# Optimization experiments

Measured on AMD Instinct MI355X. Metric: run time of the kernel, lower is better.

## Reference

```python
"""Hybrid decoder trunk: Griffin RG-LRU layers followed by stick-breaking attention layers that share one YOCO-style K/V.

Inputs: x (BATCH, SEQ, D_MODEL) float32 plus learned parameters (see setup_inputs).
Output: (BATCH, SEQ, D_MODEL).

Per layer (macaron): x += 1/2 SwiGLU(RMSNorm(x)); x += Mixer(RMSNorm(x)); x += 1/2 SwiGLU(RMSNorm(x)).
Layers 0..N_A-1 use the Griffin recurrent block (GeLU gate branch x [conv4 -> RG-LRU] branch).
The residual stream after the last RG-LRU layer is normed and projected ONCE to keys/values
(per-head RMS-normed keys) that every later stick-breaking layer attends to with its own queries.
"""
import jax, jax.numpy as jnp
from jax import lax

D_MODEL = 1024
BATCH = 4
SEQ = 4096
DEPTH = 2

N_A = DEPTH // 2
N_B = DEPTH - N_A
D_FF = 2816
LRU_WIDTH = D_MODEL
LRU_BLOCKS = 4
LRU_BW = LRU_WIDTH // LRU_BLOCKS
CONV_W = 4
LRU_C = 8.0
N_HEADS = 16
HEAD_DIM = 64
D_ATTN = N_HEADS * HEAD_DIM
Q_BLOCK = 128
EPS = 1e-6


def rms_norm(x, gain):
    xf = x.astype(jnp.float32)
    y = xf * lax.rsqrt(jnp.mean(xf * xf, axis=-1, keepdims=True) + EPS)
    return (y * gain.astype(jnp.float32)).astype(x.dtype)


def swiglu(h, w13, w2):
    gate, up = jnp.split(h @ w13, 2, axis=-1)
    return (jax.nn.silu(gate) * up) @ w2


def causal_depthwise_conv(x, w, b):
    S = x.shape[1]
    xp = jnp.pad(x, ((0, 0), (CONV_W - 1, 0), (0, 0)))
    y = b
    for k in range(CONV_W):
        y = y + w[k] * xp[:, k:k + S]
    return y


def block_diag_linear(x, w, b):
    Bt, S, _ = x.shape
    xb = x.reshape(Bt, S, LRU_BLOCKS, LRU_BW)
    y = jnp.einsum('bsnc,ncd->bsnd', xb, w).reshape(Bt, S, LRU_WIDTH)
    return y + b


def linear_recurrence(a, u):
    def step(h, au):
        a_t, u_t = au
        h = a_t * h + u_t
        return h, h
    h0 = jnp.zeros((a.shape[0], a.shape[2]), jnp.float32)
    _, hs = lax.scan(step, h0, (jnp.swapaxes(a, 0, 1), jnp.swapaxes(u, 0, 1)))
    return jnp.swapaxes(hs, 0, 1)


def rglru_block(h, w_in, conv_w, conv_b, w_r, b_r, w_i, b_i, lam, w_out):
    gate_br, rec = jnp.split(h @ w_in, 2, axis=-1)
    gate_br = jax.nn.gelu(gate_br)
    xc = causal_depthwise_conv(rec, conv_w, conv_b)
    r = jax.nn.sigmoid(block_diag_linear(xc, w_r, b_r))
    i = jax.nn.sigmoid(block_diag_linear(xc, w_i, b_i))
    log_a = -LRU_C * r.astype(jnp.float32) * jax.nn.softplus(-lam.astype(jnp.float32))
    a = jnp.exp(log_a)
    mult = jnp.sqrt(-jnp.expm1(2.0 * log_a))
    u = mult * (i * xc).astype(jnp.float32)
    hs = linear_recurrence(a, u)
    y = hs.astype(h.dtype) * gate_br
    return y @ w_out


def heads(t):
    Bt, S, _ = t.shape
    return t.reshape(Bt, S, N_HEADS, HEAD_DIM).transpose(0, 2, 1, 3)


def shared_kv(x, kv_gain, w_kv, k_gain):
    hkv = rms_norm(x, kv_gain)
    k, v = jnp.split(hkv @ w_kv, 2, axis=-1)
    k = rms_norm(heads(k), k_gain)
    return k, heads(v)


def stick_breaking_attention(q, k, v):
    S = q.shape[2]
    scale = HEAD_DIM ** -0.5
    outs = []
    for blk in range(S // Q_BLOCK):
        q0 = blk * Q_BLOCK
        end = q0 + Q_BLOCK
        z = jnp.einsum('bhqd,bhkd->bhqk', q[:, :, q0:end], k[:, :, :end]).astype(jnp.float32) * scale
        t_pos = q0 + jnp.arange(Q_BLOCK)[:, None]
        s_pos = jnp.arange(end)[None, :]
        mask = s_pos < t_pos
        log_stay = jnp.where(mask, -jax.nn.softplus(z), 0.0)
        stay_after = lax.cumsum(log_stay, axis=3, reverse=True) - log_stay
        log_w = jax.nn.log_sigmoid(z) + stay_after
        w = jnp.where(mask, jnp.exp(log_w), 0.0)
        o = jnp.einsum('bhqk,bhkd->bhqd', w, v[:, :, :end].astype(jnp.float32))
        outs.append(o.astype(v.dtype))
    return jnp.concatenate(outs, axis=2)


def stick_breaking_block(h, k, v, w_q, q_gain, w_o):
    q = rms_norm(heads(h @ w_q), q_gain)
    o = stick_breaking_attention(q, k, v)
    Bt, _, S, _ = o.shape
    o = o.transpose(0, 2, 1, 3).reshape(Bt, S, D_ATTN)
    return o @ w_o


def setup_inputs(seed: int = 0) -> dict:
    key = jax.random.key(seed)
    keys = jax.random.split(key, 32)
    counter = [0]
    f32 = jnp.float32

    def nk():
        k = keys[counter[0]]
        counter[0] += 1
        return k

    def w(shape, fan_in, scale=1.0):
        return jax.random.normal(nk(), shape, f32) * (scale * fan_in ** -0.5)

    def gain(shape):
        return 1.0 + 0.02 * jax.random.normal(nk(), shape, f32)

    def bias(shape):
        return 0.02 * jax.random.normal(nk(), shape, f32)

    a0 = jax.random.uniform(nk(), (N_A, LRU_WIDTH), f32, 0.9, 0.999)
    return {
        "x": jax.random.normal(nk(), (BATCH, SEQ, D_MODEL), f32),
        "ffn1_norm": gain((DEPTH, D_MODEL)),
        "ffn1_w13": w((DEPTH, D_MODEL, 2 * D_FF), D_MODEL),
        "ffn1_w2": w((DEPTH, D_FF, D_MODEL), D_FF, 0.5),
        "mix_norm": gain((DEPTH, D_MODEL)),
        "a_w_in": w((N_A, D_MODEL, 2 * LRU_WIDTH), D_MODEL),
        "a_conv_w": w((N_A, CONV_W, LRU_WIDTH), CONV_W),
        "a_conv_b": bias((N_A, LRU_WIDTH)),
        "a_w_r": w((N_A, LRU_BLOCKS, LRU_BW, LRU_BW), LRU_BW),
        "a_b_r": bias((N_A, LRU_WIDTH)),
        "a_w_i": w((N_A, LRU_BLOCKS, LRU_BW, LRU_BW), LRU_BW),
        "a_b_i": bias((N_A, LRU_WIDTH)),
        "a_lambda": jnp.log(a0) - jnp.log1p(-a0),
        "a_w_out": w((N_A, LRU_WIDTH, D_MODEL), LRU_WIDTH),
        "kv_norm": gain((D_MODEL,)),
        "w_kv": w((D_MODEL, 2 * D_ATTN), D_MODEL),
        "k_norm": gain((HEAD_DIM,)),
        "b_w_q": w((N_B, D_MODEL, D_ATTN), D_MODEL),
        "q_norm": gain((N_B, HEAD_DIM)),
        "b_w_o": w((N_B, D_ATTN, D_MODEL), D_ATTN),
        "ffn2_norm": gain((DEPTH, D_MODEL)),
        "ffn2_w13": w((DEPTH, D_MODEL, 2 * D_FF), D_MODEL),
        "ffn2_w2": w((DEPTH, D_FF, D_MODEL), D_FF, 0.5),
    }


def reference(x, ffn1_norm, ffn1_w13, ffn1_w2, mix_norm, a_w_in, a_conv_w, a_conv_b,
              a_w_r, a_b_r, a_w_i, a_b_i, a_lambda, a_w_out, kv_norm, w_kv, k_norm,
              b_w_q, q_norm, b_w_o, ffn2_norm, ffn2_w13, ffn2_w2):
    k_shared = None
    v_shared = None
    for l in range(DEPTH):
        if l == N_A:
            k_shared, v_shared = shared_kv(x, kv_norm, w_kv, k_norm)
        x = x + 0.5 * swiglu(rms_norm(x, ffn1_norm[l]), ffn1_w13[l], ffn1_w2[l])
        h = rms_norm(x, mix_norm[l])
        if l < N_A:
            x = x + rglru_block(h, a_w_in[l], a_conv_w[l], a_conv_b[l], a_w_r[l], a_b_r[l],
                                a_w_i[l], a_b_i[l], a_lambda[l], a_w_out[l])
        else:
            j = l - N_A
            x = x + stick_breaking_block(h, k_shared, v_shared, b_w_q[j], q_norm[j], b_w_o[j])
        x = x + 0.5 * swiglu(rms_norm(x, ffn2_norm[l]), ffn2_w13[l], ffn2_w2[l])
    return x
```

## Files before the change

kernel.hip:

```cpp
#include <hip/hip_runtime.h>
#include <hip/hip_cooperative_groups.h>
#include <cstdio>
#include <cstdint>
#include <cmath>
namespace cg = cooperative_groups;

#ifndef MK_COOP
#define MK_COOP 1
#endif

#define LAS __attribute__((address_space(3)))
typedef unsigned short bf16_t;
typedef short bf16x8 __attribute__((ext_vector_type(8)));
typedef float f32x4 __attribute__((ext_vector_type(4)));
typedef float f32x2 __attribute__((ext_vector_type(2)));
typedef float f32x16 __attribute__((ext_vector_type(16)));
typedef unsigned u32x4 __attribute__((ext_vector_type(4)));
typedef unsigned u32x2 __attribute__((ext_vector_type(2)));

constexpr int BATCH = 4, SEQ = 4096, D = 1024, FF = 2816, NH = 16, HD = 64;
constexpr int M = BATCH * SEQ;
constexpr float EPS = 1e-6f;
constexpr float LOG2E = 1.4426950408889634f, LN2 = 0.6931471805599453f;

constexpr size_t MiB = 1u << 20, KiB = 1u << 10;
constexpr size_t WS_SS = 64 * KiB;
constexpr size_t WS_SP8 = 32 * KiB;
constexpr size_t WS_HL = 1 * MiB, WS_PC = 2 * MiB;
constexpr size_t SZ_W13 = (size_t)2 * FF * D * 2, SZ_W2 = (size_t)D * FF * 2;
constexpr size_t WS_WA13 = 4 * MiB, WS_WA2 = WS_WA13 + SZ_W13;
constexpr size_t WS_WB13 = WS_WA2 + SZ_W2, WS_WB2 = WS_WB13 + SZ_W13;
constexpr size_t WS_WKV = WS_WB2 + SZ_W2, WS_WC13 = WS_WKV + 4 * MiB, WS_WC2 = WS_WC13 + SZ_W13;
constexpr size_t WS_WIN = WS_WC2 + SZ_W2, WS_WRI = WS_WIN + 4 * MiB, WS_WOUT = WS_WRI + 1 * MiB, WS_WQ = WS_WOUT + 2 * MiB, WS_WO = WS_WQ + 2 * MiB;
constexpr size_t WS_XB = 69 * MiB;
constexpr size_t WS_ACT = 101 * MiB;
constexpr size_t WS_K = 189 * MiB, WS_VT = 221 * MiB, WS_END = 253 * MiB;
constexpr size_t WS_GB = WS_ACT, WS_U = WS_ACT + 32 * MiB, WS_REC = WS_ACT + 64 * MiB;
constexpr size_t WS_Y = WS_ACT + 96 * MiB;
constexpr size_t WS_Q = WS_ACT, WS_O = WS_ACT + 32 * MiB;
static_assert(WS_WO + 2 * MiB <= WS_XB && WS_REC + 64 * MiB <= WS_END, "ws map");

__device__ __forceinline__ unsigned cvt_pk_bf16(float lo, float hi) {
    typedef __bf16 bf16x2_t __attribute__((ext_vector_type(2)));
    f32x2 v = {lo, hi}; bf16x2_t b = __builtin_convertvector(v, bf16x2_t); return __builtin_bit_cast(unsigned, b);
}
__device__ __forceinline__ float bf_lo(unsigned w) { return __uint_as_float(w << 16); }
__device__ __forceinline__ float bf_hi(unsigned w) { return __uint_as_float(w & 0xffff0000u); }
__device__ __forceinline__ float sigm(float x) { return __builtin_amdgcn_rcpf(1.0f + __builtin_amdgcn_exp2f(-x * LOG2E)); }
__device__ __forceinline__ float gelu_tanh(float x) { return x * sigm(1.5957691216057308f * (x + 0.044715f * x * x * x)); }
__device__ __forceinline__ float wave_sum(float v) {
#pragma unroll
    for (int o = 1; o < 64; o <<= 1) v += __shfl_xor(v, o);
    return v;
}
#define LDS_WAIT() asm volatile("s_waitcnt lgkmcnt(0)" ::: "memory")

namespace pg8 {
constexpr int BM = 256, BK = 64, HALF = 128, HTB = HALF * BK * 2, STAGE_BYTES = 8 * HTB, NXCD = 8, WGM = 4;
__host__ __device__ __forceinline__ int lds_byte(int r, int c) { const int st = (r >> 4) * 2 + (c >> 5), rr = r & 15, cc = c & 31, ob = rr * 64 + cc * 2; return st * 1024 + (ob ^ (((ob >> 9) & 1) << 5)); }
__host__ __device__ __forceinline__ void stage_rc(int b, int& R, int& C) { const int st = b / 1024, sb = b % 1024, swz = sb ^ (((sb >> 9) & 1) << 5); R = (st >> 1) * 16 + swz / 64; C = (st & 1) * 32 + (swz % 64) / 2; }
__host__ __device__ __forceinline__ int perm32(int rho) { const int n = rho >> 4, i = rho & 15; return 8 * (i >> 2) + 4 * n + (i & 3); }

struct Unit { int pm, pn; };
struct Gemm { const bf16_t* A; const bf16_t* Bt; int M, N, K, lda, adiv; };

static_assert((16384 / BM) % WGM == 0, "row panels must fill whole groups");
struct StaticOrder {
    int nM, nN, nwg, G, c;
    __device__ void init(int M_, int N_, int G_, int c_) { nM = M_ / BM; nN = N_ / BM; nwg = nM * nN; G = G_; c = c_; }
    __device__ bool next(int i, Unit& u) const {
        const long L = (long)i * G + c; if (L >= nwg) return false;
        int wgid = (int)L; { const int q = nwg / NXCD, r = nwg % NXCD, xcd = wgid % NXCD, off = wgid / NXCD; wgid = (xcd < r ? xcd * (q + 1) : r * (q + 1) + (xcd - r) * q) + off; }
        const int nig = WGM * nN, gid = wgid / nig, fm = gid * WGM; constexpr int gsz = WGM;
        u.pm = fm + ((wgid % nig) % gsz); u.pn = (wgid % nig) / gsz; return true;
    }
};

template <class Epi, bool ALIGN_EPI>
__device__ __forceinline__ void gemm_phase(LAS unsigned char* lds, const Gemm g, const StaticOrder& S, const Epi& E) {
    const int tid = threadIdx.x, wid = __builtin_amdgcn_readfirstlane(tid >> 6), lane = tid & 63, wr = wid >> 2, wc = wid & 3, fr = lane & 15, fq = lane >> 4;
    const int K = g.K, nt = K / BK, lda = g.lda;
    unsigned voffA[2], voffB[2];
#pragma unroll
    for (int i = 0; i < 2; ++i) { int R, C; stage_rc(tid * 16 + i * 8192, R, C); const int Rb = (R & ~31) + perm32(R & 31);
        voffA[i] = (unsigned)(R * lda + C) * 2u; voffB[i] = (unsigned)(Rb * K + C) * 2u; }
    const size_t kstep = (size_t)(BK * 2);
    const size_t hA = (size_t)HALF * lda * 2, hB = (size_t)HALF * K * 2;
    const size_t tA = 2 * hA, tB = 2 * hB;
    const unsigned ldsw = (unsigned)wid * 1024u;
    const int aoff = lds_byte(wr * 64 + fr, fq * 8), boff = lds_byte(wc * 32 + fr, fq * 8);
#define PG8_SA(b, h) (((b) * 2 + (h)) * HTB)
#define PG8_SB(b, h) ((4 + (b) * 2 + (h)) * HTB)
#define PG8_STAGE(bufoff, gbase, voff) do { _Pragma("unroll") for (int _i = 0; _i < 2; ++_i) \
        __builtin_amdgcn_global_load_lds((const unsigned*)((const char*)(gbase) + (voff)[_i]), (LAS unsigned*)(lds + (bufoff) + ldsw + _i * 8192), 16, 0, 0); } while (0)
#define PG8_LDA(dst, b, h) do { _Pragma("unroll") for (int m = 0; m < 4; ++m) _Pragma("unroll") for (int k = 0; k < 2; ++k) dst[m][k] = *(const LAS bf16x8*)(lds + PG8_SA(b, h) + aoff + m * 2048 + k * 1024); } while (0)
#define PG8_LDB(dst, b, h) do { _Pragma("unroll") for (int n = 0; n < 2; ++n) _Pragma("unroll") for (int k = 0; k < 2; ++k) dst[n][k] = *(const LAS bf16x8*)(lds + PG8_SB(b, h) + boff + n * 2048 + k * 1024); } while (0)
#define PG8_MMA(ai, bj, At, Bt) do { __builtin_amdgcn_s_setprio(1); _Pragma("unroll") for (int m = 0; m < 4; ++m) _Pragma("unroll") for (int n = 0; n < 2; ++n) _Pragma("unroll") for (int k = 0; k < 2; ++k) \
        acc[ai][bj][m][n] = __builtin_amdgcn_mfma_f32_16x16x32_bf16(Bt[n][k], At[m][k], acc[ai][bj][m][n], 0, 0, 0); __builtin_amdgcn_s_setprio(0); } while (0)
#define PG8_WAIT_V(n) asm volatile("s_waitcnt vmcnt(" #n ")" ::: "memory")
#define PG8_WAIT_L(n) asm volatile("s_waitcnt lgkmcnt(" #n ")" ::: "memory")
#define PG8_BAR __builtin_amdgcn_s_barrier()
#define PG8_SCHED __builtin_amdgcn_sched_barrier(0)
#define PG8_ABASE(u) ((const char*)g.A + (size_t)(u).pm * tA + (g.adiv ? (size_t)((u).pn / g.adiv) * K * 2 : (size_t)0))
#define PG8_BBASE(u) ((const char*)g.Bt + (size_t)(u).pn * tB)
    Unit cur, nxt; int ui = 0;
    if (!S.next(0, cur)) return;
    f32x4 acc[2][2][4][2];
#pragma unroll
    for (int a = 0; a < 2; ++a)
#pragma unroll
        for (int b = 0; b < 2; ++b)
#pragma unroll
            for (int m = 0; m < 4; ++m)
#pragma unroll
                for (int n = 0; n < 2; ++n) acc[a][b][m][n] = (f32x4){0.f, 0.f, 0.f, 0.f};
    bf16x8 At[4][2], B0[2][2], B1[2][2];
    const char* cA = PG8_ABASE(cur); const char* cB = PG8_BBASE(cur);
    PG8_STAGE(PG8_SB(0, 0), cB, voffB); PG8_STAGE(PG8_SB(0, 1), cB + hB, voffB); PG8_STAGE(PG8_SA(0, 0), cA, voffA); PG8_STAGE(PG8_SA(0, 1), cA + hA, voffA);
    if (wr == 1) PG8_BAR;
    PG8_WAIT_V(2); PG8_BAR;
    PG8_STAGE(PG8_SB(1, 0), cB + kstep, voffB); PG8_STAGE(PG8_SA(1, 0), cA + kstep, voffA); PG8_STAGE(PG8_SB(1, 1), cB + hB + kstep, voffB);
    PG8_WAIT_V(6); PG8_BAR;
    for (;;) {
        const bool has_next = S.next(ui + 1, nxt);
        const char* nA = has_next ? PG8_ABASE(nxt) : cA; const char* nB = has_next ? PG8_BBASE(nxt) : cB;
#pragma unroll 1
        for (int t = 0; t < nt; t += 2) {
            const bool last = (t == nt - 2);
            const char* a1 = cA + (size_t)(t + 1) * kstep;
            const char* a2 = last ? nA : cA + (size_t)(t + 2) * kstep; const char* b2 = last ? nB : cB + (size_t)(t + 2) * kstep;
            const char* a3 = a2 + kstep; const char* b3 = b2 + kstep;
            PG8_LDB(B0, 0, 0); PG8_LDB(B1, 0, 1); PG8_SCHED; PG8_LDA(At, 0, 0); PG8_STAGE(PG8_SA(1, 1), a1 + hA, voffA);
            PG8_WAIT_V(8); PG8_WAIT_L(0); PG8_BAR; PG8_MMA(0, 0, At, B0); PG8_MMA(0, 1, At, B1); PG8_BAR; PG8_SCHED;
            PG8_LDA(At, 0, 1); PG8_STAGE(PG8_SB(0, 0), b2, voffB); PG8_STAGE(PG8_SB(0, 1), b2 + hB, voffB); PG8_STAGE(PG8_SA(0, 0), a2, voffA);
            PG8_WAIT_V(8); PG8_WAIT_L(0); PG8_BAR; PG8_MMA(1, 0, At, B0); PG8_MMA(1, 1, At, B1); PG8_BAR; PG8_SCHED;
            PG8_LDB(B0, 1, 0); PG8_LDB(B1, 1, 1); PG8_SCHED; PG8_LDA(At, 1, 0); PG8_STAGE(PG8_SA(0, 1), a2 + hA, voffA);
            PG8_WAIT_V(8); PG8_WAIT_L(0); PG8_BAR; PG8_MMA(0, 0, At, B0); PG8_MMA(0, 1, At, B1); PG8_BAR; PG8_SCHED;
            PG8_LDA(At, 1, 1); PG8_STAGE(PG8_SB(1, 0), b3, voffB); PG8_STAGE(PG8_SB(1, 1), b3 + hB, voffB); PG8_STAGE(PG8_SA(1, 0), a3, voffA);
            PG8_WAIT_V(8); PG8_WAIT_L(0); PG8_BAR; PG8_MMA(1, 0, At, B0); PG8_MMA(1, 1, At, B1); PG8_BAR; PG8_SCHED;
        }
        if constexpr (ALIGN_EPI) { if (wr == 0) PG8_BAR; }
        E(acc, cur, wr, wc, fr, fq);
        if (!has_next) break;
#pragma unroll
        for (int a = 0; a < 2; ++a)
#pragma unroll
            for (int b = 0; b < 2; ++b)
#pragma unroll
                for (int m = 0; m < 4; ++m)
#pragma unroll
                    for (int n = 0; n < 2; ++n) acc[a][b][m][n] = (f32x4){0.f, 0.f, 0.f, 0.f};
        cur = nxt; cA = nA; cB = nB; ++ui;
        if constexpr (ALIGN_EPI) { if (wr == 1) PG8_BAR; }
    }
    PG8_WAIT_V(0);
    if constexpr (!ALIGN_EPI) { if (wr == 0) PG8_BAR; }
    PG8_BAR;
#undef PG8_SA
#undef PG8_SB
#undef PG8_STAGE
#undef PG8_LDA
#undef PG8_LDB
#undef PG8_MMA
#undef PG8_WAIT_V
#undef PG8_WAIT_L
#undef PG8_BAR
#undef PG8_SCHED
#undef PG8_ABASE
#undef PG8_BBASE
}

typedef f32x4 Acc[2][2][4][2];
__device__ __forceinline__ float rstd_of(const float* ss, int row) { return 1.0f / sqrtf(ss[row] * (1.0f / D) + EPS); }

__device__ __forceinline__ void rstd8(const float* ss, int rbase, float (&rs)[2][4]) {
    float t[2][4];
#pragma unroll
    for (int ai = 0; ai < 2; ++ai)
#pragma unroll
        for (int m = 0; m < 4; ++m) t[ai][m] = ss[rbase + ai * HALF + m * 16];
#pragma unroll
    for (int ai = 0; ai < 2; ++ai)
#pragma unroll
        for (int m = 0; m < 4; ++m) rs[ai][m] = __builtin_amdgcn_rsqf(t[ai][m] * (1.0f / D) + EPS);
}
__device__ __forceinline__ void epi_swiglu(const Acc& acc, int pm, int pnf, int wr, int wc, int fr, int fq, const float* ss, bf16_t* act) {
    const int col = pnf * 128 + wc * 32 + 8 * fq;
    float rs8[2][4]; rstd8(ss, pm * BM + wr * 64 + fr, rs8);
#pragma unroll
    for (int ai = 0; ai < 2; ++ai)
#pragma unroll
        for (int m = 0; m < 4; ++m) {
            const int row = pm * BM + ai * HALF + wr * 64 + m * 16 + fr; const float rs = rs8[ai][m];
            float o[8];
#pragma unroll
            for (int n = 0; n < 2; ++n)
#pragma unroll
                for (int j = 0; j < 4; ++j) { const float gt = acc[ai][0][m][n][j] * rs, up = acc[ai][1][m][n][j] * rs; o[n * 4 + j] = gt * sigm(gt) * up; }
            u32x4 w; w.x = cvt_pk_bf16(o[0], o[1]); w.y = cvt_pk_bf16(o[2], o[3]); w.z = cvt_pk_bf16(o[4], o[5]); w.w = cvt_pk_bf16(o[6], o[7]);
            __builtin_nontemporal_store(w, (u32x4*)(act + (size_t)row * FF + col));
        }
}
struct EpiSwiglu { const float* ss; bf16_t* act;
    __device__ __forceinline__ void operator()(const Acc& acc, const Unit& u, int wr, int wc, int fr, int fq) const { epi_swiglu(acc, u.pm, u.pn, wr, wc, fr, fq, ss, act); } };

template <bool IN_F32, bool FINAL> struct EpiResid { const float* xin; float* xout; bf16_t* xb; float* ssn; float alpha; LAS float* red;
    __device__ __forceinline__ void operator()(const Acc& acc, const Unit& u, int wr, int wc, int fr, int fq) const {
        const size_t cbase = (size_t)u.pn * BM + wc * 32 + 8 * fq;
#pragma unroll
        for (int ai = 0; ai < 2; ++ai) {
            f32x4 xr[4][2][2];
#pragma unroll
            for (int m = 0; m < 4; ++m)
#pragma unroll
                for (int bj = 0; bj < 2; ++bj) {
                    const size_t off = (size_t)(u.pm * BM + ai * HALF + wr * 64 + m * 16 + fr) * D + cbase + bj * HALF;
                    if (IN_F32) { xr[m][bj][0] = *(const f32x4*)(xin + off); xr[m][bj][1] = *(const f32x4*)(xin + off + 4); }
                    else { const u32x4 xw = *(const u32x4*)(xb + off); xr[m][bj][0] = __builtin_bit_cast(f32x4, xw); }
                }
#pragma unroll
            for (int m = 0; m < 4; ++m) {
                const int row = u.pm * BM + ai * HALF + wr * 64 + m * 16 + fr; float sq = 0.f;
#pragma unroll
                for (int bj = 0; bj < 2; ++bj) {
                    const size_t off = (size_t)row * D + cbase + bj * HALF;
                    f32x4 x0, x1;
                    if (IN_F32) { x0 = xr[m][bj][0]; x1 = xr[m][bj][1]; }
// ... 152 lines not shown
    unsigned sum, cnt, mine, sp = 0u;
    for (;;) {
        sum = 0u; cnt = 0u; mine = 0u;
#pragma unroll
        for (unsigned j = 0; j < 16; ++j) { const unsigned c = xb_ld(&bar[XB_XCNT(j)]); sum += c; cnt += (c > 0u) ? 1u : 0u; mine = (j == x) ? c : mine; }
        if (sum == G) break;
        __builtin_amdgcn_s_sleep(1);
        if ((++sp & 255u) == 0u) { if (xb_ld(&bar[XB_TMO])) break; if (sp > XB_SPIN_CAP) { atomicAdd(&bar[XB_TMO], 1u); break; } }
    }
    nloc = mine > 0u ? mine : 1u; nx = cnt > 0u ? cnt : 1u;
}
__device__ __forceinline__ void xcd_barrier(const XcdBarrier& b) {
    asm volatile("s_waitcnt vmcnt(0)" ::: "memory");
    __syncthreads();
    if (threadIdx.x == 0) {
        unsigned* bar = b.bar;
        __builtin_amdgcn_s_waitcnt(0);
        unsigned nloc = b.st[0], nx = b.st[1];
        if (nloc == 0u) { xcd_barrier_complete(bar, b.x, nloc, nx); b.st[0] = nloc; b.st[1] = nx; }
        const unsigned old = xb_add(&bar[XB_XSUB(b.x)], 1u);
        const unsigned gen = old / nloc;
        if (old + 1u == (gen + 1u) * nloc) {
            __builtin_amdgcn_fence(__ATOMIC_RELEASE, "agent");
            asm volatile("s_waitcnt vmcnt(0)" ::: "memory");
            const unsigned og = xb_add(&bar[XB_TOP], 1u);
            const unsigned tg = og / nx;
            if (og + 1u == (tg + 1u) * nx) xb_add(&bar[XB_TOPGEN], 1u);
            else XB_SPIN(xb_ld(&bar[XB_TOPGEN]) == tg, bar);
            __builtin_amdgcn_fence(__ATOMIC_ACQUIRE, "agent");
            xb_add(&bar[XB_XGEN(b.x)], 1u);
            asm volatile("s_waitcnt vmcnt(0)" ::: "memory");
        } else {
            XB_SPIN(xb_ld(&bar[XB_XGEN(b.x)]) == gen, bar);
            __builtin_amdgcn_fence(__ATOMIC_ACQUIRE, "agent");
            asm volatile("s_waitcnt vmcnt(0)" ::: "memory");
        }
    }
    __syncthreads();
}

constexpr int N_PHASES = 18;
constexpr int NWAVES = 8, NTHR = NWAVES * 64;
constexpr int MISC_OFF = 8 * 16896, LDS_BYTES = MISC_OFF + 256;

struct Args { const float* in[23]; float* out; unsigned char* ws; int ph_lo, ph_hi; };

struct Frame { LAS unsigned char* lds; int tid, lane, wave, G, gw, NGW; };

struct CvtDesc { const float* W; const float* W2; bf16_t* dst; const float* gain; int ldw, K, nb, mode; };
constexpr int SCR_STRIDE = 64 * 65 * 4;
__device__ __forceinline__ void cvt_item(const CvtDesc& d, int local, LAS float* scr, int lane) {
    const int kb = local / d.nb, gI = local % d.nb, k0 = 64 * kb, n0 = 64 * gI;
    const int l16 = lane & 15, l4 = lane >> 4, n = n0 + 4 * l16;
    const float* W = d.W; int c0;
    if (d.mode == 0) c0 = n;
    else if (d.mode == 1) { const int tile = n >> 8, bj = (n >> 7) & 1, j0 = n & 127; c0 = bj * FF + tile * 128 + j0; }
    else if (d.mode == 2) { const int pn = n >> 8, bj = (n >> 7) & 1, wc = (n >> 5) & 3, j0 = n & 31; c0 = 256 * pn + 64 * wc + 32 * bj + j0; }
    else { const int t = n >> 8, blk = t >> 1, half = t & 1, which = (n >> 7) & 1, j0 = n & 127; W = (which ? d.W2 : d.W) + (size_t)blk * 65536; c0 = half * 128 + j0; }
    const float* wp = W + (size_t)(k0 + l4) * d.ldw + c0;
    f32x4 v[16];
#pragma unroll
    for (int i = 0; i < 16; ++i) v[i] = *(const f32x4*)(wp + (size_t)(4 * i) * d.ldw);
    if (d.gain) {
#pragma unroll
        for (int i = 0; i < 16; ++i) v[i] *= d.gain[k0 + 4 * i + l4];
    }
#pragma unroll
    for (int i = 0; i < 16; ++i) { LAS float* s = scr + (4 * i + l4) * 65 + 4 * l16; s[0] = v[i][0]; s[1] = v[i][1]; s[2] = v[i][2]; s[3] = v[i][3]; }
    LDS_WAIT(); asm volatile("" ::: "memory");
    const int c = lane & 7;
#pragma unroll
    for (int j = 0; j < 8; ++j) { const int nn = (lane >> 3) + 8 * j; const LAS float* s = scr + (8 * c) * 65 + nn;
        u32x4 o; o.x = cvt_pk_bf16(s[0 * 65], s[1 * 65]); o.y = cvt_pk_bf16(s[2 * 65], s[3 * 65]); o.z = cvt_pk_bf16(s[4 * 65], s[5 * 65]); o.w = cvt_pk_bf16(s[6 * 65], s[7 * 65]);
        *(u32x4*)(d.dst + (size_t)(n0 + nn) * d.K + k0 + 8 * c) = o; }
    LDS_WAIT(); asm volatile("" ::: "memory");
}
enum { I_X = 0, I_F1N, I_F1W13, I_F1W2, I_MIXN, I_AWIN, I_ACW, I_ACB, I_AWR, I_ABR, I_AWI, I_ABI, I_ALAM, I_AWOUT, I_KVN, I_WKV, I_KN, I_BWQ, I_QN, I_BWO, I_F2N, I_F2W13, I_F2W2 };
constexpr int IT_W13 = (D / 64) * (2 * FF / 64), IT_W2 = (FF / 64) * (D / 64), IT_2048 = (D / 64) * (2048 / 64), IT_1024 = (D / 64) * (D / 64), IT_RI = (256 / 64) * (2048 / 64);
__device__ __forceinline__ CvtDesc cvt_desc(const Args& a, int id) {
    unsigned char* ws = a.ws; CvtDesc d; d.W2 = nullptr; d.gain = nullptr;
    switch (id) {
    case 0: d = {a.in[I_F1W13], nullptr, (bf16_t*)(ws + WS_WA13), a.in[I_F1N], 2 * FF, D, 2 * FF / 64, 1}; break;
    case 1: d = {a.in[I_F1W2], nullptr, (bf16_t*)(ws + WS_WA2), nullptr, D, FF, D / 64, 0}; break;
    case 2: d = {a.in[I_F2W13], nullptr, (bf16_t*)(ws + WS_WB13), a.in[I_F2N], 2 * FF, D, 2 * FF / 64, 1}; break;
    case 3: d = {a.in[I_F2W2], nullptr, (bf16_t*)(ws + WS_WB2), nullptr, D, FF, D / 64, 0}; break;
    case 4: d = {a.in[I_WKV], nullptr, (bf16_t*)(ws + WS_WKV), a.in[I_KVN], 2048, D, 2048 / 64, 2}; break;
    case 5: d = {a.in[I_F1W13] + (size_t)D * 2 * FF, nullptr, (bf16_t*)(ws + WS_WC13), a.in[I_F1N] + D, 2 * FF, D, 2 * FF / 64, 1}; break;
    case 6: d = {a.in[I_F1W2] + (size_t)FF * D, nullptr, (bf16_t*)(ws + WS_WC2), nullptr, D, FF, D / 64, 0}; break;
    case 7: d = {a.in[I_AWIN], nullptr, (bf16_t*)(ws + WS_WIN), a.in[I_MIXN], 2048, D, 2048 / 64, 0}; break;
    case 8: d = {a.in[I_AWR], a.in[I_AWI], (bf16_t*)(ws + WS_WRI), nullptr, 256, 256, 2048 / 64, 3}; break;
    case 9: d = {a.in[I_AWOUT], nullptr, (bf16_t*)(ws + WS_WOUT), nullptr, D, D, D / 64, 0}; break;
    case 10: d = {a.in[I_BWQ], nullptr, (bf16_t*)(ws + WS_WQ), a.in[I_MIXN] + D, D, D, D / 64, 2}; break;
    case 11: d = {a.in[I_BWO], nullptr, (bf16_t*)(ws + WS_WO), nullptr, D, D, D / 64, 0}; break;
    case 12: d = {a.in[I_F2W13] + (size_t)D * 2 * FF, nullptr, (bf16_t*)(ws + WS_WA13), a.in[I_F2N] + D, 2 * FF, D, 2 * FF / 64, 1}; break;
    default: d = {a.in[I_F2W2] + (size_t)FF * D, nullptr, (bf16_t*)(ws + WS_WA2), nullptr, D, FF, D / 64, 0}; break;
    }
    return d;
}
__device__ __forceinline__ int cvt_items(int id) {
    switch (id) { case 0: case 2: case 5: case 12: return IT_W13; case 1: case 3: case 6: case 13: return IT_W2; case 4: case 7: return IT_2048; case 8: return IT_RI; default: return IT_1024; }
}
__device__ __forceinline__ void cvt_range(const Args& a, const Frame& F, int id_lo, int id_hi, int wg_lo, int wg_n) {
    LAS float* scr = (LAS float*)(F.lds + F.wave * 16896);
    int total = 0; for (int id = id_lo; id < id_hi; ++id) total += cvt_items(id);
    const int rank = (int)blockIdx.x - wg_lo; if (rank < 0 || rank >= wg_n) return;
    for (int it = rank * NWAVES + F.wave; it < total; it += wg_n * NWAVES) {
        int r = it, id = id_lo; while (r >= cvt_items(id)) { r -= cvt_items(id); ++id; }
        const CvtDesc d = cvt_desc(a, id); cvt_item(d, r, scr, F.lane);
    }
}

__device__ __forceinline__ void p0_rows(const Args& a, const Frame& F) {
    const float* x = a.in[I_X]; bf16_t* xb = (bf16_t*)(a.ws + WS_XB); float* ss = (float*)(a.ws + WS_SS);
    for (int m = F.gw; m < M; m += 2 * F.NGW) {
        const int m2 = m + F.NGW;
        const bool has2 = m2 < M;
        const f32x4* xr = (const f32x4*)(x + (size_t)m * D) + F.lane; const f32x4* xr2 = (const f32x4*)(x + (size_t)(has2 ? m2 : m) * D) + F.lane;
        f32x4 v[4], v2[4]; float s = 0.f, s2 = 0.f;
#pragma unroll
        for (int j = 0; j < 4; ++j) { v[j] = xr[64 * j]; v2[j] = xr2[64 * j]; }
#pragma unroll
        for (int j = 0; j < 4; ++j) { s += (v[j][0] * v[j][0] + v[j][1] * v[j][1]) + (v[j][2] * v[j][2] + v[j][3] * v[j][3]); s2 += (v2[j][0] * v2[j][0] + v2[j][1] * v2[j][1]) + (v2[j][2] * v2[j][2] + v2[j][3] * v2[j][3]); }
        s = wave_sum(s); s2 = wave_sum(s2);
        u32x2* o = (u32x2*)(xb + (size_t)m * D) + F.lane; u32x2* o2 = (u32x2*)(xb + (size_t)m2 * D) + F.lane;
#pragma unroll
        for (int j = 0; j < 4; ++j) { u32x2 w; w.x = cvt_pk_bf16(v[j][0], v[j][1]); w.y = cvt_pk_bf16(v[j][2], v[j][3]); o[64 * j] = w;
            if (has2) { u32x2 w2; w2.x = cvt_pk_bf16(v2[j][0], v2[j][1]); w2.y = cvt_pk_bf16(v2[j][2], v2[j][3]); o2[64 * j] = w2; } }
        if (F.lane == 0) { ss[m] = s; if (has2) ss[m2] = s2; }
    }
    for (int i = blockIdx.x * NTHR + F.tid; i < 5 * M; i += F.G * NTHR) ss[M + i] = 0.f;
    if (blockIdx.x == 0) for (int c = F.tid; c < D; c += NTHR) { const float l = a.in[I_ALAM][c]; ((float*)(a.ws + WS_SP8))[c] = -8.0f * LOG2E * (fmaxf(-l, 0.f) + log1pf(expf(-fabsf(l)))); }
}

__device__ __forceinline__ void conv_phase(const Args& a, const Frame& F) {
    const bf16_t* rec = (const bf16_t*)(a.ws + WS_REC); bf16_t* xc = (bf16_t*)(a.ws + WS_Y);
    constexpr int CR = 16, NITEM = (M / CR) * 4;
    for (int it = F.gw; it < NITEM; it += F.NGW) {
        const int cq = it & 3, m0 = (it >> 2) * CR, t0 = m0 & (SEQ - 1), ch = cq * 256 + 4 * F.lane;
        f32x4 w[4];
#pragma unroll
        for (int k = 0; k < 4; ++k) w[k] = *(const f32x4*)(a.in[I_ACW] + k * D + ch);
        const f32x4 bv = *(const f32x4*)(a.in[I_ACB] + ch);
        u32x2 rw[CR + 3];
#pragma unroll
        for (int i = 0; i < CR + 3; ++i) { const int r = m0 - 3 + i; rw[i] = (i >= 3 || t0 > 0) ? *(const u32x2*)(rec + (size_t)r * D + ch) : (u32x2){0u, 0u}; }
#pragma unroll
        for (int i = 0; i < CR; ++i) {
            f32x4 y = bv;
#pragma unroll
            for (int k = 0; k < 4; ++k) { const u32x2 q = rw[i + k]; y += w[k] * (f32x4){bf_lo(q.x), bf_hi(q.x), bf_lo(q.y), bf_hi(q.y)}; }
            u32x2 o; o.x = cvt_pk_bf16(y[0], y[1]); o.y = cvt_pk_bf16(y[2], y[3]); *(u32x2*)(xc + (size_t)(m0 + i) * D + ch) = o;
        }
    }
}

constexpr int SC_L = 64, SC_C = SEQ / SC_L;
__device__ __forceinline__ void scan_a(const Args& a, const Frame& F) {
    const bf16_t* av = (const bf16_t*)(a.ws + WS_REC); const bf16_t* uv = (const bf16_t*)(a.ws + WS_U);
    f32x4* hl = (f32x4*)(a.ws + WS_HL); f32x4* pc = (f32x4*)(a.ws + WS_PC);
    if (F.tid >= 256) return;
    for (int item = blockIdx.x * 256 + F.tid; item < BATCH * SC_C * 256; item += F.G * 256) {
        const int cgp = item & 255, bc = item >> 8; const size_t row0 = (size_t)bc * SC_L;
        f32x4 h = {0.f, 0.f, 0.f, 0.f}, p = {1.f, 1.f, 1.f, 1.f};
#pragma unroll 8
        for (int t = 0; t < SC_L; ++t) { const u32x2 aw = *(const u32x2*)(av + (row0 + t) * D + 4 * cgp); const f32x4 aa = {__builtin_amdgcn_exp2f(bf_lo(aw.x)), __builtin_amdgcn_exp2f(bf_hi(aw.x)), __builtin_amdgcn_exp2f(bf_lo(aw.y)), __builtin_amdgcn_exp2f(bf_hi(aw.y))}; const u32x2 uw = *(const u32x2*)(uv + (row0 + t) * D + 4 * cgp);
            const f32x4 uu = {bf_lo(uw.x), bf_hi(uw.x), bf_lo(uw.y), bf_hi(uw.y)}; h = aa * h + uu; p = p * aa; }
        hl[item] = h; pc[item] = p;
    }
}
__device__ __forceinline__ void scan_a_local(const Args& a, const Frame& F) {
    asm volatile("s_waitcnt vmcnt(0)" ::: "memory"); __syncthreads();
    const bf16_t* av = (const bf16_t*)(a.ws + WS_REC); const bf16_t* uv = (const bf16_t*)(a.ws + WS_U);
    f32x4* hl = (f32x4*)(a.ws + WS_HL); f32x4* pc = (f32x4*)(a.ws + WS_PC);
    pg8::StaticOrder S; S.init(M, 2048, F.G, (int)blockIdx.x); pg8::Unit u0, mine;
    const int sel = F.tid >> 7, t = F.tid & 127, ck4 = t >> 5, cgl = t & 31;
    for (int i0 = 0; S.next(i0, u0); i0 += 4) {
        if (!S.next(i0 + sel, mine)) continue;
        const size_t row0 = (size_t)mine.pm * 256 + ck4 * SC_L; const int cgp = mine.pn * 32 + cgl;
        f32x4 h = {0.f, 0.f, 0.f, 0.f}, p = {1.f, 1.f, 1.f, 1.f};
#pragma unroll 8
        for (int tt = 0; tt < SC_L; ++tt) { const u32x2 aw = *(const u32x2*)(av + (row0 + tt) * D + 4 * cgp); const f32x4 aa = {__builtin_amdgcn_exp2f(bf_lo(aw.x)), __builtin_amdgcn_exp2f(bf_hi(aw.x)), __builtin_amdgcn_exp2f(bf_lo(aw.y)), __builtin_amdgcn_exp2f(bf_hi(aw.y))};
            const u32x2 uw = *(const u32x2*)(uv + (row0 + tt) * D + 4 * cgp);
            const f32x4 uu = {bf_lo(uw.x), bf_hi(uw.x), bf_lo(uw.y), bf_hi(uw.y)}; h = aa * h + uu; p = p * aa; }
        const int item = (int)(row0 / SC_L) * 256 + cgp;
        hl[item] = h; pc[item] = p;
    }
}
__device__ __forceinline__ void scan_b(const Args& a, const Frame& F) {
    const bf16_t* av = (const bf16_t*)(a.ws + WS_REC); const bf16_t* uv = (const bf16_t*)(a.ws + WS_U); const bf16_t* gb = (const bf16_t*)(a.ws + WS_GB); bf16_t* yb = (bf16_t*)(a.ws + WS_Y);
    const f32x4* hl = (const f32x4*)(a.ws + WS_HL); const f32x4* pc = (const f32x4*)(a.ws + WS_PC);
    if (F.tid >= 256) return;
    for (int item = blockIdx.x * 256 + F.tid; item < BATCH * SC_C * 256; item += F.G * 256) {
        const int cgp = item & 255, bc = item >> 8, ck = bc & (SC_C - 1), b0 = bc - ck; const size_t row0 = (size_t)bc * SC_L;
        f32x4 h = {0.f, 0.f, 0.f, 0.f};
        int j = 0;
        for (; j + 8 <= ck; j += 8) {
            f32x4 pp[8], hh[8];
#pragma unroll
            for (int e = 0; e < 8; ++e) { pp[e] = pc[(b0 + j + e) * 256 + cgp]; hh[e] = hl[(b0 + j + e) * 256 + cgp]; }
#pragma unroll
            for (int e = 0; e < 8; ++e) h = pp[e] * h + hh[e];
        }
        for (; j < ck; ++j) h = pc[(b0 + j) * 256 + cgp] * h + hl[(b0 + j) * 256 + cgp];
#pragma unroll 8
        for (int t = 0; t < SC_L; ++t) { const size_t off = (row0 + t) * D + 4 * cgp; const u32x2 aw = *(const u32x2*)(av + off); const f32x4 aa = {__builtin_amdgcn_exp2f(bf_lo(aw.x)), __builtin_amdgcn_exp2f(bf_hi(aw.x)), __builtin_amdgcn_exp2f(bf_lo(aw.y)), __builtin_amdgcn_exp2f(bf_hi(aw.y))}; const u32x2 uw = *(const u32x2*)(uv + off);
            const f32x4 uu = {bf_lo(uw.x), bf_hi(uw.x), bf_lo(uw.y), bf_hi(uw.y)}; h = aa * h + uu;
            const u32x2 gw = *(const u32x2*)(gb + off); u32x2 o; o.x = cvt_pk_bf16(h[0] * bf_lo(gw.x), h[1] * bf_hi(gw.x)); o.y = cvt_pk_bf16(h[2] * bf_lo(gw.y), h[3] * bf_hi(gw.y));
            *(u32x2*)(yb + off) = o; }
    }
}

constexpr float SB_TINY = 5.42e-20f;
struct SbFrag { bf16x8 kf[4]; bf16x8 vf[2][2]; };
constexpr int ATT_KSTR = 1088, ATT_VOFF = 4 * ATT_KSTR, ATT_SLOT = ATT_VOFF + 4096, WAVE_LDS = 2 * ATT_SLOT;
__device__ __forceinline__ void sb_dma(LAS unsigned char* slot, const bf16_t* kg, const bf16_t* vg, int k0) {
    const bf16_t* k = kg + (size_t)k0 * D; const bf16_t* v = vg + k0;
#define SB_GLDS(g, o) __builtin_amdgcn_global_load_lds((const unsigned*)(g), (LAS unsigned*)(slot + (o)), 16, 0, 0)
    SB_GLDS(k, 0); SB_GLDS(k + 8 * D, ATT_KSTR); SB_GLDS(k + 16 * D, 2 * ATT_KSTR); SB_GLDS(k + 24 * D, 3 * ATT_KSTR);
    SB_GLDS(v, ATT_VOFF); SB_GLDS(v + (size_t)16 * SEQ, ATT_VOFF + 1024); SB_GLDS(v + (size_t)32 * SEQ, ATT_VOFF + 2048); SB_GLDS(v + (size_t)48 * SEQ, ATT_VOFF + 3072);
#undef SB_GLDS
}
template <int N> __device__ __forceinline__ void sb_wait() { asm volatile("s_waitcnt vmcnt(%0)" :: "n"(N) : "memory"); }
struct SbAddr { int k[4]; int v[4]; };
__device__ __forceinline__ void sb_read(SbFrag& f, const LAS unsigned char* slot, const SbAddr& ad) {
#pragma unroll
    for (int d0 = 0; d0 < 4; ++d0) f.kf[d0] = *(const LAS bf16x8*)(slot + ad.k[d0]);
#pragma unroll
    for (int dh = 0; dh < 2; ++dh)
#pragma unroll
        for (int mm = 0; mm < 2; ++mm) f.vf[dh][mm] = *(const LAS bf16x8*)(slot + ad.v[dh * 2 + mm]);
}
template <bool DIAG> __device__ __forceinline__ void sb_tile(const SbFrag& f, const bf16x8 (&qf)[4], f32x16& o0, f32x16& o1, float& carry, int lim, int hi) {
    f32x16 s;
#pragma unroll
    for (int r = 0; r < 16; ++r) s[r] = 0.f;
#pragma unroll
    for (int d0 = 0; d0 < 4; ++d0) s = __builtin_amdgcn_mfma_f32_32x32x16_bf16(f.kf[d0], qf[d0], s, 0, 0, 0);
    float wv[16], t[16]; float run, zmax = -3.0e38f;
#pragma unroll
    for (int r = 0; r < 16; ++r) { zmax = fmaxf(zmax, s[r]); t[r] = __builtin_amdgcn_exp2f(s[r]); if (DIAG) t[r] = (r < lim) ? t[r] : 0.f; }
    if (!__any(zmax > 7.2f)) {
        float G = 1.f;
#pragma unroll
        for (int r = 0; r < 16; ++r) { wv[r] = t[r] * G; G *= 1.0f + t[r]; }
        run = __builtin_amdgcn_rcpf(G);
#pragma unroll
        for (int r = 0; r < 16; ++r) wv[r] *= run;
    } else {
        run = 1.f;
#pragma unroll
        for (int r = 15; r >= 0; --r) {
            float stay = __builtin_amdgcn_rcpf(1.0f + t[r]);
            float beta = 1.0f - stay;
            if (DIAG) { const bool ok = r < lim; stay = ok ? stay : 1.0f; beta = ok ? beta : 0.f; }
            wv[r] = beta * run; run *= stay;
        }
    }
    const float other = __shfl_xor(run, 32);
    const float base = carry * (hi == 0 ? other : 1.0f);
    carry *= run * other;
    u32x4 p0, p1;
    p0.x = cvt_pk_bf16(wv[0] * base, wv[1] * base); p0.y = cvt_pk_bf16(wv[2] * base, wv[3] * base); p0.z = cvt_pk_bf16(wv[4] * base, wv[5] * base); p0.w = cvt_pk_bf16(wv[6] * base, wv[7] * base);
    p1.x = cvt_pk_bf16(wv[8] * base, wv[9] * base); p1.y = cvt_pk_bf16(wv[10] * base, wv[11] * base); p1.z = cvt_pk_bf16(wv[12] * base, wv[13] * base); p1.w = cvt_pk_bf16(wv[14] * base, wv[15] * base);
    const bf16x8 pa0 = __builtin_bit_cast(bf16x8, p0), pa1 = __builtin_bit_cast(bf16x8, p1);
    o0 = __builtin_amdgcn_mfma_f32_32x32x16_bf16(pa0, f.vf[0][0], o0, 0, 0, 0); o0 = __builtin_amdgcn_mfma_f32_32x32x16_bf16(pa1, f.vf[0][1], o0, 0, 0, 0);
    o1 = __builtin_amdgcn_mfma_f32_32x32x16_bf16(pa0, f.vf[1][0], o1, 0, 0, 0); o1 = __builtin_amdgcn_mfma_f32_32x32x16_bf16(pa1, f.vf[1][1], o1, 0, 0, 0);
}
__device__ __forceinline__ void sb_unit(const bf16_t* Q, const bf16_t* K, const bf16_t* VT, bf16_t* O, int b, int h, int qb, int lane, LAS unsigned char* slotA, LAS unsigned char* slotB, const SbAddr& ad) {
    const int j = lane & 31, hi = lane >> 5, q0 = qb * 32; const size_t rowbase = (size_t)b * SEQ;
    const bf16_t* qp = Q + (rowbase + q0 + j) * D + h * HD + 8 * hi;
    bf16x8 qf[4];
#pragma unroll
    for (int d0 = 0; d0 < 4; ++d0) qf[d0] = *(const bf16x8*)(qp + 16 * d0);
    const int k8w = lane >> 3, cw = (lane & 7) ^ k8w, aw = lane >> 4, d16w = 4 * ((lane >> 2) & 3) + aw, pw = (lane & 3) ^ aw;
    const bf16_t* kg = K + (rowbase + k8w) * D + h * HD + 8 * cw;
    const bf16_t* vg = VT + ((size_t)(b * NH + h) * HD + d16w) * SEQ + 8 * pw;
    f32x16 o0, o1;
#pragma unroll
    for (int r = 0; r < 16; ++r) { o0[r] = 0.f; o1[r] = 0.f; }
    float carry = 1.f;
    SbFrag f;
    sb_dma(slotA, kg, vg, q0);
    sb_dma(slotB, kg, vg, qb > 0 ? q0 - 32 : 0);
    sb_wait<8>(); sb_read(f, slotA, ad);
    sb_tile<true>(f, qf, o0, o1, carry, j - 16 * hi, hi);
    for (int kt = qb - 1; kt >= 0; kt -= 2) {
        sb_dma(slotA, kg, vg, (kt > 0 ? kt - 1 : 0) * 32);
        sb_wait<8>(); sb_read(f, slotB, ad);
        sb_tile<false>(f, qf, o0, o1, carry, 64, hi);
        if (kt == 0 || __all(carry < SB_TINY)) break;
        sb_dma(slotB, kg, vg, (kt > 1 ? kt - 2 : 0) * 32);
        sb_wait<8>(); sb_read(f, slotA, ad);
        sb_tile<false>(f, qf, o0, o1, carry, 64, hi);
        if (__all(carry < SB_TINY)) break;
    }
    sb_wait<0>();
    bf16_t* op = O + (rowbase + q0) * D + h * HD + j;
#pragma unroll
    for (int r = 0; r < 16; ++r) { const int qr = (r & 3) + 8 * (r >> 2) + 4 * hi;
        op[(size_t)qr * D] = (bf16_t)(cvt_pk_bf16(o0[r], 0.f) & 0xffffu); op[(size_t)qr * D + 32] = (bf16_t)(cvt_pk_bf16(o1[r], 0.f) & 0xffffu); }
}
__device__ __forceinline__ void attn_phase(const Args& a, const Frame& F) {
    const bf16_t* Q = (const bf16_t*)(a.ws + WS_Q); const bf16_t* K = (const bf16_t*)(a.ws + WS_K); const bf16_t* VT = (const bf16_t*)(a.ws + WS_VT); bf16_t* O = (bf16_t*)(a.ws + WS_O);
    constexpr int NQB = SEQ / 32, NU = BATCH * NH * NQB;
    LAS unsigned char* slotA = F.lds + F.wave * WAVE_LDS;
    SbAddr ad;
    { const int j = F.lane & 31, hi = F.lane >> 5, key = 16 * ((j >> 2) & 1) + (j & 3) + 4 * (j >> 3), ki = key >> 3, k8 = key & 7;
#pragma unroll
      for (int d0 = 0; d0 < 4; ++d0) ad.k[d0] = ki * ATT_KSTR + (8 * k8 + ((2 * d0 + hi) ^ k8)) * 16;
#pragma unroll
      for (int dh = 0; dh < 2; ++dh)
#pragma unroll
          for (int mm = 0; mm < 2; ++mm) { const int dd = 32 * dh + j, vi = dd >> 4, d16 = dd & 15, a_ = d16 & 3, b_ = d16 >> 2, p = 2 * hi + mm; ad.v[dh * 2 + mm] = ATT_VOFF + vi * 1024 + (16 * a_ + 4 * b_ + (p ^ a_)) * 16; } }
    for (int u = F.gw; u < NU; u += F.NGW) { const int bh = u / NQB, qb = u % NQB; sb_unit(Q, K, VT, O, bh / NH, bh % NH, qb, F.lane, slotA, slotA + ATT_SLOT, ad); }
}

__global__ void __launch_bounds__(NTHR) fwd_kernel(Args args) {
    extern __shared__ __attribute__((aligned(16))) unsigned char lds_raw[];
    Frame F; F.lds = (LAS unsigned char*)lds_raw; F.tid = threadIdx.x; F.lane = F.tid & 63; F.wave = __builtin_amdgcn_readfirstlane(F.tid >> 6);
    F.G = gridDim.x; F.gw = blockIdx.x * NWAVES + F.wave; F.NGW = F.G * NWAVES;
    unsigned char* ws = args.ws;
    float* ss = (float*)(ws + WS_SS); LAS float* RED = (LAS float*)(F.lds + 131072);
    const int lo = args.ph_lo, hi = args.ph_hi;
#if MK_COOP
    cg::grid_group grid = cg::this_grid();
    volatile LAS unsigned* MISC = (volatile LAS unsigned*)(F.lds + MISC_OFF);
    if (F.tid < 16) MISC[F.tid] = 0u;
    __syncthreads();
    const XcdBarrier xbar = xcd_barrier_post((unsigned*)ws, MISC + 8);
    if (hi > N_PHASES) grid.sync();
#define SEAM(k) do { if (lo <= (k) && (k) + 1 < hi) xcd_barrier(xbar); } while (0)
#else
#define SEAM(k) do { } while (0)
#endif
#ifndef PH_MASK
#define PH_MASK 0x3ffff
#endif
#define IN(k) (((PH_MASK >> (k)) & 1) && lo <= (k) && (k) < hi)
    using namespace pg8;
    bf16_t* XB = (bf16_t*)(ws + WS_XB); bf16_t* ACT = (bf16_t*)(ws + WS_ACT);
    const int bx = blockIdx.x;
#define RUN_GEMM(EPI, ALIGN, Aptr, Bptr, N_, K_, lda_, adiv_, ...) do { Gemm g{(const bf16_t*)(Aptr), (const bf16_t*)(Bptr), M, (N_), (K_), (lda_), (adiv_)}; StaticOrder S; S.init(M, (N_), F.G, bx); \
        EPI E{__VA_ARGS__}; gemm_phase<EPI, ALIGN>(F.lds, g, S, E); } while (0)

#ifndef DUP_MASK
#define DUP_MASK 0
#endif
#if MK_COOP
#define REDO_BAR() xcd_barrier(xbar)
#else
#define REDO_BAR() do { } while (0)
#endif
#define PHASE(k, ...) do { if (IN(k)) { __VA_ARGS__; if ((DUP_MASK >> (k)) & 1) { REDO_BAR(); __VA_ARGS__; } } SEAM(k); } while (0)
    PHASE(0, cvt_range(args, F, 0, 1, 0, F.G); p0_rows(args, F));
    const int T22 = (64 * 22) % F.G, T30 = (64 * 30) % F.G;
    PHASE(1, RUN_GEMM(EpiSwiglu, true, XB, ws + WS_WA13, 2 * FF, D, D, 0, ss, ACT); cvt_range(args, F, 1, 4, T22, F.G - T22); cvt_range(args, F, 7, 10, T22, F.G - T22));
    PHASE(2, RUN_GEMM(EpiResidIn, true, ACT, ws + WS_WA2, D, FF, FF, 0, args.in[I_X], nullptr, XB, ss + M, 0.5f, RED));
    PHASE(3, RUN_GEMM(EpiWin, true, XB, ws + WS_WIN, 2048, D, D, 0, ss + M, (bf16_t*)(ws + WS_GB), (bf16_t*)(ws + WS_REC)));
    PHASE(4, conv_phase(args, F));
    PHASE(5, RUN_GEMM(EpiGate, true, ws + WS_Y, ws + WS_WRI, 2048, 256, D, 2, (const bf16_t*)(ws + WS_Y), args.in[I_ABR], args.in[I_ABI], (const float*)(ws + WS_SP8), (bf16_t*)(ws + WS_REC), (bf16_t*)(ws + WS_U)); scan_a_local(args, F));
    PHASE(7, scan_b(args, F));
    PHASE(8, RUN_GEMM(EpiResidMid, true, ws + WS_Y, ws + WS_WOUT, D, D, D, 0, nullptr, nullptr, XB, ss + 2 * M, 1.0f, RED));
    PHASE(9, RUN_GEMM(EpiSwiglu, true, XB, ws + WS_WB13, 2 * FF, D, D, 0, ss + 2 * M, ACT); cvt_range(args, F, 4, 7, T22, F.G - T22));
    PHASE(10, RUN_GEMM(EpiResidMid, true, ACT, ws + WS_WB2, D, FF, FF, 0, nullptr, nullptr, XB, ss + 3 * M, 0.5f, RED));
    PHASE(11, RUN_GEMM(EpiKvSwiglu, true, XB, ws + WS_WKV, 2048 + 2 * FF, D, D, 0, ss + 3 * M, args.in[I_KN], (bf16_t*)(ws + WS_K), (bf16_t*)(ws + WS_VT), ACT); cvt_range(args, F, 10, 14, T30, F.G - T30));
    PHASE(12, RUN_GEMM(EpiResidMid, true, ACT, ws + WS_WC2, D, FF, FF, 0, nullptr, nullptr, XB, ss + 4 * M, 0.5f, RED));
    PHASE(13, RUN_GEMM(EpiQ, true, XB, ws + WS_WQ, D, D, D, 0, ss + 4 * M, args.in[I_QN], (bf16_t*)(ws + WS_Q)));
    PHASE(14, attn_phase(args, F));
    PHASE(15, RUN_GEMM(EpiResidMid, true, ws + WS_O, ws + WS_WO, D, D, D, 0, nullptr, nullptr, XB, ss + 5 * M, 1.0f, RED));
    PHASE(16, RUN_GEMM(EpiSwiglu, true, XB, ws + WS_WA13, 2 * FF, D, D, 0, ss + 5 * M, ACT));
    PHASE(17, RUN_GEMM(EpiResidOut, true, ACT, ws + WS_WA2, D, FF, FF, 0, nullptr, args.out, XB, nullptr, 0.5f, RED));
}

extern "C" void kernel_launch(void* const* d_in, const int* in_sizes, int n_in, void* d_out, int out_size, void* d_ws, size_t ws_size, hipStream_t stream) {
    static int grid = 0;
    if (grid == 0) {
        if (n_in != 23 || out_size != M * D || ws_size < WS_END) { fprintf(stderr, "kernel_launch: unexpected problem (n_in %d out %d ws %zu)\n", n_in, out_size, ws_size); grid = -1; return; }
        int dev = 0, cus = 0, per_cu = 0;
        (void)hipGetDevice(&dev); (void)hipDeviceGetAttribute(&cus, hipDeviceAttributeMultiprocessorCount, dev);
        if (hipFuncSetAttribute((const void*)fwd_kernel, hipFuncAttributeMaxDynamicSharedMemorySize, LDS_BYTES) != hipSuccess) { fprintf(stderr, "kernel_launch: hipFuncSetAttribute failed\n"); grid = -1; return; }
        if (hipOccupancyMaxActiveBlocksPerMultiprocessor(&per_cu, (const void*)fwd_kernel, NTHR, LDS_BYTES) != hipSuccess || per_cu < 1) { fprintf(stderr, "kernel_launch: occupancy query says %d\n", per_cu); per_cu = 1; }
        (void)hipGetLastError();
        grid = cus * 1;
        if (grid <= 0) grid = 256;
    }
    if (grid < 0) return;
    Args a{};
    for (int i = 0; i < 23; ++i) a.in[i] = (const float*)d_in[i];
    a.out = (float*)d_out; a.ws = (unsigned char*)d_ws;
#if MK_COOP
    a.ph_lo = 0; a.ph_hi = N_PHASES;
    if (hipMemsetAsync(d_ws, 0, 16 * KiB, stream) != hipSuccess) { fprintf(stderr, "kernel_launch: memset of the barrier words failed\n"); return; }
    void* kargs[] = {&a};
    hipError_t e = hipLaunchCooperativeKernel((const void*)fwd_kernel, dim3(grid), dim3(NTHR), kargs, LDS_BYTES, stream);
    if (e != hipSuccess) fprintf(stderr, "kernel_launch: cooperative launch failed: %s (grid %d)\n", hipGetErrorString(e), grid);
#else
    for (int p = 0; p < N_PHASES; ++p) { a.ph_lo = p; a.ph_hi = p + 1; hipLaunchKernelGGL(fwd_kernel, dim3(grid), dim3(NTHR), LDS_BYTES, stream, a); }
#endif
}
```

Before: 1.357 ms.

## Fuse causal conv into W_in GEMM phase with block-local tiles and edge fixup

Removes the separate conv phase and its grid barrier. Each block now computes the depthwise conv on the rec tiles it just produced in the W_in GEMM, using a rotated tile order so a block owns the matching rec column tiles. Rows at 256-row tile boundaries are stashed to a small workspace region. The first three rows of each tile are fixed up at the start of the next phase, after the barrier. This adds stash traffic and more complex ordering, and the new tile order may change cache locality in the GEMM.

```diff
diff --git a/kernel.hip b/kernel.hip
--- a/kernel.hip
+++ b/kernel.hip
@@ -34,7 +34,7 @@
 constexpr size_t WS_WIN = WS_WC2 + SZ_W2, WS_WRI = WS_WIN + 4 * MiB, WS_WOUT = WS_WRI + 1 * MiB, WS_WQ = WS_WOUT + 2 * MiB, WS_WO = WS_WQ + 2 * MiB;
 constexpr size_t WS_XB = 69 * MiB;
 constexpr size_t WS_ACT = 101 * MiB;
-constexpr size_t WS_K = 189 * MiB, WS_VT = 221 * MiB, WS_END = 253 * MiB;
+constexpr size_t WS_K = 189 * MiB, WS_VT = 221 * MiB, WS_STASH = 253 * MiB, WS_END = 254 * MiB;
 constexpr size_t WS_GB = WS_ACT, WS_U = WS_ACT + 32 * MiB, WS_REC = WS_ACT + 64 * MiB;
 constexpr size_t WS_Y = WS_ACT + 96 * MiB;
 constexpr size_t WS_Q = WS_ACT, WS_O = WS_ACT + 32 * MiB;
@@ -66,13 +66,14 @@
 
 static_assert((16384 / BM) % WGM == 0, "row panels must fill whole groups");
 struct StaticOrder {
+    int rot = 0;
     int nM, nN, nwg, G, c;
     __device__ void init(int M_, int N_, int G_, int c_) { nM = M_ / BM; nN = N_ / BM; nwg = nM * nN; G = G_; c = c_; }
     __device__ bool next(int i, Unit& u) const {
         const long L = (long)i * G + c; if (L >= nwg) return false;
         int wgid = (int)L; { const int q = nwg / NXCD, r = nwg % NXCD, xcd = wgid % NXCD, off = wgid / NXCD; wgid = (xcd < r ? xcd * (q + 1) : r * (q + 1) + (xcd - r) * q) + off; }
         const int nig = WGM * nN, gid = wgid / nig, fm = gid * WGM; constexpr int gsz = WGM;
-        u.pm = fm + ((wgid % nig) % gsz); u.pn = (wgid % nig) / gsz; return true;
+        u.pm = fm + ((wgid % nig) % gsz); u.pn = (wgid % nig) / gsz; if (rot) u.pn = (u.pn + rot * i) % nN; return true;
     }
 };
 
@@ -531,6 +532,56 @@
             u32x2 o; o.x = cvt_pk_bf16(y[0], y[1]); o.y = cvt_pk_bf16(y[2], y[3]); *(u32x2*)(xc + (size_t)(m0 + i) * D + ch) = o;
         }
     }
+}
+
+__device__ __forceinline__ f32x4 bf4(u32x2 q) { return (f32x4){bf_lo(q.x), bf_hi(q.x), bf_lo(q.y), bf_hi(q.y)}; }
+__device__ __forceinline__ void conv_local(const Args& a, const Frame& F) {
+    asm volatile("s_waitcnt vmcnt(0)" ::: "memory"); __syncthreads();
+    const bf16_t* rec = (const bf16_t*)(a.ws + WS_REC); bf16_t* xc = (bf16_t*)(a.ws + WS_Y); bf16_t* stash = (bf16_t*)(a.ws + WS_STASH);
+    pg8::StaticOrder S; S.init(M, 2048, F.G, (int)blockIdx.x); S.rot = 4; pg8::Unit u;
+    for (int i = 0; S.next(i, u); ++i) {
+        if (u.pn < 4) continue;
+        const int ch = (u.pn - 4) * 256 + 4 * F.lane, R0 = u.pm * 256;
+        f32x4 w[4];
+#pragma unroll
+        for (int k = 0; k < 4; ++k) w[k] = *(const f32x4*)(a.in[I_ACW] + k * D + ch);
+        const f32x4 bv = *(const f32x4*)(a.in[I_ACB] + ch);
+        if (F.wave < 6) { const int sr = F.wave < 3 ? F.wave : 250 + F.wave;
+            *(u32x2*)(stash + ((size_t)u.pm * 6 + F.wave) * D + ch) = *(const u32x2*)(rec + (size_t)(R0 + sr) * D + ch); }
+#pragma unroll 1
+        for (int hblk = 0; hblk < 2; ++hblk) {
+            const int r0 = 3 + 32 * F.wave + 16 * hblk;
+            u32x2 rw[19];
+#pragma unroll
+            for (int q = 0; q < 19; ++q) { const int r = r0 - 3 + q; rw[q] = (r < 256) ? *(const u32x2*)(rec + (size_t)(R0 + r) * D + ch) : (u32x2){0u, 0u}; }
+#pragma unroll
+            for (int q = 0; q < 16; ++q) {
+                f32x4 y = bv;
+#pragma unroll
+                for (int k = 0; k < 4; ++k) y += w[k] * bf4(rw[q + k]);
+                u32x2 o; o.x = cvt_pk_bf16(y[0], y[1]); o.y = cvt_pk_bf16(y[2], y[3]);
+                if (r0 + q < 256) *(u32x2*)(xc + (size_t)(R0 + r0 + q) * D + ch) = o;
+            }
+        }
+    }
+}
+__device__ __forceinline__ void conv_edge(const Args& a, const Frame& F) {
+    const bf16_t* stash = (const bf16_t*)(a.ws + WS_STASH); bf16_t* xc = (bf16_t*)(a.ws + WS_Y);
+    pg8::StaticOrder S; S.init(M, 2048, F.G, (int)blockIdx.x); pg8::Unit u;
+    for (int i = 0; S.next(i, u); ++i) {
+        if (F.wave < 3) {
+            const int ch = (u.pn >> 1) * 256 + 4 * F.lane, R0 = u.pm * 256; const bool first = (R0 % SEQ) == 0;
+            f32x4 y = *(const f32x4*)(a.in[I_ACB] + ch);
+#pragma unroll
+            for (int k = 0; k < 4; ++k) { const int s = F.wave - 3 + k;
+                const f32x4 wk = *(const f32x4*)(a.in[I_ACW] + k * D + ch);
+                if (s >= 0) y += wk * bf4(*(const u32x2*)(stash + ((size_t)u.pm * 6 + s) * D + ch));
+                else if (!first) y += wk * bf4(*(const u32x2*)(stash + ((size_t)(u.pm - 1) * 6 + 6 + s) * D + ch)); }
+            u32x2 o; o.x = cvt_pk_bf16(y[0], y[1]); o.y = cvt_pk_bf16(y[2], y[3]);
+            *(u32x2*)(xc + (size_t)(R0 + F.wave) * D + ch) = o;
+        }
+    }
+    asm volatile("s_waitcnt vmcnt(0)" ::: "memory"); __syncthreads();
 }
 
 constexpr int SC_L = 64, SC_C = SEQ / SC_L;
@@ -735,9 +786,9 @@
     const int T22 = (64 * 22) % F.G, T30 = (64 * 30) % F.G;
     PHASE(1, RUN_GEMM(EpiSwiglu, true, XB, ws + WS_WA13, 2 * FF, D, D, 0, ss, ACT); cvt_range(args, F, 1, 4, T22, F.G - T22); cvt_range(args, F, 7, 10, T22, F.G - T22));
     PHASE(2, RUN_GEMM(EpiResidIn, true, ACT, ws + WS_WA2, D, FF, FF, 0, args.in[I_X], nullptr, XB, ss + M, 0.5f, RED));
-    PHASE(3, RUN_GEMM(EpiWin, true, XB, ws + WS_WIN, 2048, D, D, 0, ss + M, (bf16_t*)(ws + WS_GB), (bf16_t*)(ws + WS_REC)));
-    PHASE(4, conv_phase(args, F));
-    PHASE(5, RUN_GEMM(EpiGate, true, ws + WS_Y, ws + WS_WRI, 2048, 256, D, 2, (const bf16_t*)(ws + WS_Y), args.in[I_ABR], args.in[I_ABI], (const float*)(ws + WS_SP8), (bf16_t*)(ws + WS_REC), (bf16_t*)(ws + WS_U)); scan_a_local(args, F));
+    PHASE(3, { Gemm g{(const bf16_t*)XB, (const bf16_t*)(ws + WS_WIN), M, 2048, D, D, 0}; StaticOrder S; S.init(M, 2048, F.G, bx); S.rot = 4;
+        EpiWin E{ss + M, (bf16_t*)(ws + WS_GB), (bf16_t*)(ws + WS_REC)}; gemm_phase<EpiWin, true>(F.lds, g, S, E); } conv_local(args, F));
+    PHASE(5, conv_edge(args, F); RUN_GEMM(EpiGate, true, ws + WS_Y, ws + WS_WRI, 2048, 256, D, 2, (const bf16_t*)(ws + WS_Y), args.in[I_ABR], args.in[I_ABI], (const float*)(ws + WS_SP8), (bf16_t*)(ws + WS_REC), (bf16_t*)(ws + WS_U)); scan_a_local(args, F));
     PHASE(7, scan_b(args, F));
     PHASE(8, RUN_GEMM(EpiResidMid, true, ws + WS_Y, ws + WS_WOUT, D, D, D, 0, nullptr, nullptr, XB, ss + 2 * M, 1.0f, RED));
     PHASE(9, RUN_GEMM(EpiSwiglu, true, XB, ws + WS_WB13, 2 * FF, D, D, 0, ss + 2 * M, ACT); cvt_range(args, F, 4, 7, T22, F.G - T22));
```

Result: no change. 1.349 ms (-0.6%).
